# Performance work log

Measured on AMD Instinct MI355X. Metric: run time of the kernel, lower is better.

## Reference

```python
"""Hybrid bidirectional encoder trunk: DEPTH interleaved layers, applied with the same weights to two request groups.

Layer l uses token mixer (l mod 2): even layers use dilated sliding-window attention (LongNet-style
mixture of dilations, denominator-weighted merge), odd layers use banded windowed grouped-query attention
with a learned per-head sink logit. Each mixer branch is widened Mamba-block style with a SiLU gate path.
Both use ALiBi. Every layer is adaLN-modulated by a per-sequence conditioning vector and post-normalised
with DeepNorm residual scaling: x <- LN(alpha*x + gate*mixer(x*(1+scale)+shift)).

Inputs : x_prompt (BATCH, SEQ, D_MODEL), x_sample (DEC_BATCH, DEC_SEQ, D_MODEL),
         c_prompt (BATCH, D_MODEL), c_sample (DEC_BATCH, D_MODEL), per-layer weights.
Outputs: (y_prompt (BATCH, SEQ, D_MODEL), y_sample (DEC_BATCH, DEC_SEQ, D_MODEL)).
"""
import jax, jax.numpy as jnp
from jax import lax
import numpy as np

D_MODEL = 1024
BATCH = 4
SEQ = 8192
DEPTH = 4
DEC_BATCH = 8
DEC_SEQ = 4096

N_MIXERS = 2
HEAD_DIM = 64
E_MIX = D_MODEL
A_GROUPS = ((128, 1), (512, 4), (2048, 16))
N_GROUPS_A = len(A_GROUPS)
H_A = E_MIX // HEAD_DIM
BLK_A = 64
QKV_A = 3 * N_GROUPS_A * E_MIX
IN_A = QKV_A + E_MIX
H_B = E_MIX // HEAD_DIM
KV_B = 4
REP_B = H_B // KV_B
WIN_B = 128
BLK_B = 128
DQ_B = H_B * HEAD_DIM
DKV_B = KV_B * HEAD_DIM
IN_B = DQ_B + 2 * DKV_B + E_MIX
N_LAYERS_A = (DEPTH + 1) // 2
N_LAYERS_B = DEPTH // 2
DEEPNORM_ALPHA = (2.0 * DEPTH) ** 0.25
DEEPNORM_BETA = (8.0 * DEPTH) ** -0.25
LN_EPS = 1e-5


def _alibi_slopes(n):
    return jnp.asarray(2.0 ** (-8.0 * np.arange(1, n + 1) / n), dtype=jnp.float32)


def _layernorm(h, g, b):
    h32 = h.astype(jnp.float32)
    mu = jnp.mean(h32, axis=-1, keepdims=True)
    var = jnp.mean(jnp.square(h32 - mu), axis=-1, keepdims=True)
    return ((h32 - mu) * lax.rsqrt(var + LN_EPS) * g.astype(jnp.float32) + b.astype(jnp.float32)).astype(h.dtype)


def _dilated_group(q, k, v, dil, n_side, slopes):
    """q,k,v: (B,S,H,Dh). Query t attends to t + dil*j, |j| <= n_side. Returns out (B,S,H,Dh) f32, lse (B,S,H)."""
    B, S, H, Dh = q.shape
    L = S // dil
    nb = -(-L // BLK_A)
    Lp = nb * BLK_A

    def to_res(t):
        t = t.reshape(B, L, dil, H, Dh).transpose(0, 2, 1, 3, 4)
        return jnp.pad(t, ((0, 0), (0, 0), (0, Lp - L), (0, 0), (0, 0)))

    def band(t):
        t = jnp.pad(t, ((0, 0), (0, 0), (BLK_A, BLK_A), (0, 0), (0, 0))).reshape(B, dil, nb + 2, BLK_A, H, Dh)
        return jnp.concatenate([t[:, :, :-2], t[:, :, 1:-1], t[:, :, 2:]], axis=3)

    qb = to_res(q).reshape(B, dil, nb, BLK_A, H, Dh)
    kb = band(to_res(k))
    vb = band(to_res(v))
    s = jnp.einsum('bgnqhd,bgnkhd->bgnhqk', qb, kb, preferred_element_type=jnp.float32) * (Dh ** -0.5)
    i = jnp.arange(BLK_A)[:, None]
    j = jnp.arange(3 * BLK_A)[None, :]
    rel = j - BLK_A - i
    kpos = jnp.arange(nb)[:, None, None] * BLK_A + (j - BLK_A)[None]
    valid = (jnp.abs(rel) <= n_side)[None] & (kpos >= 0) & (kpos < L)
    bias = -slopes[:, None, None] * (dil * jnp.abs(rel)).astype(jnp.float32)[None]
    s = jnp.where(valid[:, None], s + bias, -jnp.inf)
    m = jnp.max(s, axis=-1, keepdims=True)
    p = jnp.exp(s - m)
    den = jnp.sum(p, axis=-1, keepdims=True)
    o = jnp.einsum('bgnhqk,bgnkhd->bgnqhd', p / den, vb.astype(jnp.float32))
    lse = (m + jnp.log(den))[..., 0]
    o = o.reshape(B, dil, Lp, H, Dh)[:, :, :L].transpose(0, 2, 1, 3, 4).reshape(B, S, H, Dh)
    lse = lse.transpose(0, 1, 2, 4, 3).reshape(B, dil, Lp, H)[:, :, :L].transpose(0, 2, 1, 3).reshape(B, S, H)
    return o, lse


def _mixer_a(u, w_in, w_out):
    B, S, _ = u.shape
    proj = u @ w_in
    qkv = proj[..., :QKV_A].reshape(B, S, N_GROUPS_A, 3, H_A, HEAD_DIM)
    z = proj[..., QKV_A:]
    slopes = _alibi_slopes(H_A)
    outs, lses = [], []
    for g, (win, dil) in enumerate(A_GROUPS):
        o, l = _dilated_group(qkv[:, :, g, 0], qkv[:, :, g, 1], qkv[:, :, g, 2], dil, win // (2 * dil), slopes)
        outs.append(o)
        lses.append(l)
    wts = jax.nn.softmax(jnp.stack(lses), axis=0)[..., None]
    att = jnp.sum(wts * jnp.stack(outs), axis=0).reshape(B, S, E_MIX).astype(u.dtype)
    return (att * jax.nn.silu(z)) @ w_out


def _mixer_b(u, w_in, w_out, sink):
    B, S, _ = u.shape
    nb = S // BLK_B
    proj = u @ w_in
    q = proj[..., :DQ_B].reshape(B, nb, BLK_B, KV_B, REP_B, HEAD_DIM)
    k = proj[..., DQ_B:DQ_B + DKV_B].reshape(B, S, KV_B, HEAD_DIM)
    v = proj[..., DQ_B + DKV_B:DQ_B + 2 * DKV_B].reshape(B, S, KV_B, HEAD_DIM)
    z = proj[..., DQ_B + 2 * DKV_B:]

    def band(t):
        t = jnp.pad(t, ((0, 0), (BLK_B, BLK_B), (0, 0), (0, 0))).reshape(B, nb + 2, BLK_B, KV_B, HEAD_DIM)
        return jnp.concatenate([t[:, :-2], t[:, 1:-1], t[:, 2:]], axis=2)

    kb, vb = band(k), band(v)
    s = jnp.einsum('bnqgrd,bnkgd->bngrqk', q, kb, preferred_element_type=jnp.float32) * (HEAD_DIM ** -0.5)
    i = jnp.arange(BLK_B)[:, None]
    j = jnp.arange(3 * BLK_B)[None, :]
    rel = j - BLK_B - i
    kpos = jnp.arange(nb)[:, None, None] * BLK_B + (j - BLK_B)[None]
    valid = (jnp.abs(rel) <= WIN_B)[None] & (kpos >= 0) & (kpos < S)
    slopes = _alibi_slopes(H_B).reshape(KV_B, REP_B)
    bias = -slopes[:, :, None, None] * jnp.abs(rel).astype(jnp.float32)
    s = jnp.where(valid[:, None, None], s + bias, -jnp.inf)
    snk = sink.astype(jnp.float32).reshape(KV_B, REP_B)[:, :, None, None]
    m = jnp.maximum(jnp.max(s, axis=-1, keepdims=True), snk)
    p = jnp.exp(s - m)
    den = jnp.sum(p, axis=-1, keepdims=True) + jnp.exp(snk - m)
    o = jnp.einsum('bngrqk,bnkgd->bnqgrd', p / den, vb.astype(jnp.float32))
    o = o.reshape(B, S, E_MIX).astype(u.dtype)
    return (o * jax.nn.silu(z)) @ w_out


def _trunk(x, c, w_mod, b_mod, ln_g, ln_b, w_in_a, w_out_a, w_in_b, w_out_b, sink_b):
    for l in range(DEPTH):
        mod = jax.nn.silu(c) @ w_mod[l] + b_mod[l]
        shift, scale, gate = jnp.split(mod[:, None, :], 3, axis=-1)
        u = x * (1 + scale) + shift
        if l % N_MIXERS == 0:
            y = _mixer_a(u, w_in_a[l // N_MIXERS], w_out_a[l // N_MIXERS])
        else:
            y = _mixer_b(u, w_in_b[l // N_MIXERS], w_out_b[l // N_MIXERS], sink_b[l // N_MIXERS])
        x = _layernorm(DEEPNORM_ALPHA * x + gate * y, ln_g[l], ln_b[l])
    return x


def setup_inputs(seed: int = 0) -> dict:
    key = jax.random.key(seed)
    ks = jax.random.split(key, 15)
    f32 = jnp.float32
    d_sc = D_MODEL ** -0.5
    e_sc = E_MIX ** -0.5
    return {
        "x_prompt": jax.random.normal(ks[0], (BATCH, SEQ, D_MODEL), f32),
        "x_sample": jax.random.normal(ks[1], (DEC_BATCH, DEC_SEQ, D_MODEL), f32),
        "c_prompt": jax.random.normal(ks[2], (BATCH, D_MODEL), f32),
        "c_sample": jax.random.normal(ks[3], (DEC_BATCH, D_MODEL), f32),
        "w_mod": jax.random.normal(ks[4], (DEPTH, D_MODEL, 3 * D_MODEL), f32) * (0.5 * d_sc),
        "b_mod": jax.random.normal(ks[5], (DEPTH, 3 * D_MODEL), f32) * 0.01,
        "ln_g": 1.0 + 0.02 * jax.random.normal(ks[6], (DEPTH, D_MODEL), f32),
        "ln_b": 0.02 * jax.random.normal(ks[7], (DEPTH, D_MODEL), f32),
        "w_in_a": jax.random.normal(ks[8], (N_LAYERS_A, D_MODEL, IN_A), f32) * d_sc,
        "w_out_a": jax.random.normal(ks[9], (N_LAYERS_A, E_MIX, D_MODEL), f32) * (e_sc * DEEPNORM_BETA),
        "w_in_b": jax.random.normal(ks[10], (N_LAYERS_B, D_MODEL, IN_B), f32) * d_sc,
        "w_out_b": jax.random.normal(ks[11], (N_LAYERS_B, E_MIX, D_MODEL), f32) * (e_sc * DEEPNORM_BETA),
        "sink_b": jax.random.normal(ks[12], (N_LAYERS_B, H_B), f32),
    }


def reference(x_prompt, x_sample, c_prompt, c_sample, w_mod, b_mod, ln_g, ln_b,
              w_in_a, w_out_a, w_in_b, w_out_b, sink_b):
    y_prompt = _trunk(x_prompt, c_prompt, w_mod, b_mod, ln_g, ln_b, w_in_a, w_out_a, w_in_b, w_out_b, sink_b)
    y_sample = _trunk(x_sample, c_sample, w_mod, b_mod, ln_g, ln_b, w_in_a, w_out_a, w_in_b, w_out_b, sink_b)
    return (y_prompt, y_sample)
```

## Files before the change

### kernel.hip

```cpp
#include <hip/hip_runtime.h>
#include <hip/hip_cooperative_groups.h>
#include <cstdio>
#include <cstdint>
namespace cg = cooperative_groups;
namespace pg8 {
#define PG8_LAS __attribute__((address_space(3)))
typedef unsigned short bf16_t;
typedef short bf16x8 __attribute__((ext_vector_type(8)));
typedef float f32x4 __attribute__((ext_vector_type(4)));
typedef unsigned u32x4 __attribute__((ext_vector_type(4)));
constexpr int BM = 256, BK = 64, HALF = 128, HTB = HALF * BK * 2  , STAGE_BYTES = 8 * HTB, NXCD = 8, WGM = 8;

__host__ __device__ __forceinline__ int lds_byte(int r, int c) { const int st = (r >> 4) * 2 + (c >> 5), rr = r & 15, cc = c & 31, ob = rr * 64 + cc * 2; return st * 1024 + (ob ^ (((ob >> 9) & 1) << 5)); }
__host__ __device__ __forceinline__ void stage_rc(int b, int& R, int& C) { const int st = b / 1024, sb = b % 1024, swz = sb ^ (((sb >> 9) & 1) << 5); R = (st >> 1) * 16 + swz / 64; C = (st & 1) * 32 + (swz % 64) / 2; }
__host__ __device__ __forceinline__ int perm32(int rho) { const int n = rho >> 4, i = rho & 15; return 8 * (i >> 2) + 4 * n + (i & 3); }

struct Unit { int pm, pn; };
struct Gemm { const bf16_t* A; const bf16_t* Bt; int M, N, K; };

struct StaticOrder {
    int nM, nN, nwg, G, c;
    __host__ __device__ void init(int M, int N, int G_, int c_) { nM = M / BM; nN = N / BM; nwg = nM * nN; G = G_; c = c_; }
    __host__ __device__ bool next(int i, Unit& u) const {
        const long L = (long)i * G + c; if (L >= nwg) return false;
// ... 147 lines not shown
            PG8_BAR; PG8_WAIT_L(0); PG8_MMA(1, 0, At, B0); PG8_BAR; PG8_SCHED;
            PG8_STAGE(PG8_SB(0, 1), b2 + hstep, voffB);
            PG8_WAIT_V(6); PG8_BAR; PG8_MMA(1, 1, At, B1); PG8_BAR;
            PG8_LDB(B0, 1, 0); PG8_SCHED; PG8_LDA(At, 1, 0); PG8_STAGE(PG8_SA(0, 1), a2 + hstep, voffA);
            PG8_WAIT_L(8); PG8_BAR; PG8_WAIT_L(0); PG8_MMA(0, 0, At, B0); PG8_BAR; PG8_SCHED;
            PG8_LDB(B1, 1, 1); PG8_STAGE(PG8_SB(1, 0), b3, voffB);
            PG8_BAR; PG8_WAIT_L(0); PG8_MMA(0, 1, At, B1); PG8_BAR;
            PG8_LDA(At, 1, 1); PG8_STAGE(PG8_SA(1, 0), a3, voffA);
            PG8_BAR; PG8_WAIT_L(0); PG8_MMA(1, 0, At, B0); PG8_BAR; PG8_SCHED;
            PG8_STAGE(PG8_SB(1, 1), b3 + hstep, voffB);
            PG8_WAIT_V(6); PG8_BAR; PG8_MMA(1, 1, At, B1); PG8_BAR;
            }
        }
        if constexpr (ALIGN_EPI) { if (wr == 0) PG8_BAR; }
        if constexpr (!Epi::AFTER_DRAIN) { E(acc, cur, wr, wc, fr, fq); S.done(cur); }
        if (!has_next) break;
#pragma unroll
        for (int a = 0; a < 2; ++a)
#pragma unroll
            for (int b = 0; b < 2; ++b)
#pragma unroll
                for (int m = 0; m < 4; ++m)
#pragma unroll
                    for (int n = 0; n < 2; ++n) acc[a][b][m][n] = (f32x4){0.f, 0.f, 0.f, 0.f};
        cur = nxt; cA = nA; cB = nB; ++ui;
        if constexpr (ALIGN_EPI) { if (wr == 1) PG8_BAR; }
    }
    PG8_WAIT_V(0);
    if constexpr (!ALIGN_EPI) { if (wr == 0) PG8_BAR; }
    PG8_BAR;
    if constexpr (Epi::AFTER_DRAIN) { E.fused(acc, cur, wr, wc, fr, fq, lds, wid, lane); S.done(cur); }
#undef PG8_SA
#undef PG8_SB
#undef PG8_STAGE
#undef PG8_LDA
#undef PG8_LDB
#undef PG8_MMA
#undef PG8_WAIT_V
#undef PG8_WAIT_L
#undef PG8_BAR
#undef PG8_SCHED
}
}
constexpr int DM = 1024, NTOK = 65536, NPROMPT = 32768, NB = 12, DEPTH = 4;
constexpr int IN_A = 10240, IN_B = 2560;
constexpr int CH_A = 8192, NCH_A = 8, CH_B = 32768, NCH_B = 2;
constexpr float LN_EPS = 1e-5f;
constexpr float LOG2E = 1.4426950408889634f;
constexpr float CSCALE = 0.125f * LOG2E;
constexpr size_t MiB = 1u << 20;
constexpr size_t WS_MOD = 0, CTL_ZERO_BYTES = 1 * MiB;
constexpr size_t WS_BAR = 640 * 1024;
constexpr size_t WS_WINA = 2 * MiB;
constexpr size_t WS_WOUTA = 42 * MiB;
constexpr size_t WS_WINB = 46 * MiB;
constexpr size_t WS_WOUTB = 56 * MiB;
constexpr size_t WS_U = 64 * MiB;
constexpr size_t WS_ATT = 192 * MiB;
constexpr size_t WS_PROJ = 320 * MiB;
constexpr size_t WS_END = 480 * MiB;
constexpr int LDS_BYTES = 147456;
constexpr int NWAVES = 8;

#define LAS __attribute__((address_space(3)))
typedef unsigned short bf16_t;
typedef short bf16x8 __attribute__((ext_vector_type(8)));
typedef short s16x4 __attribute__((ext_vector_type(4)));
typedef float f32x4 __attribute__((ext_vector_type(4)));
typedef float f32x2 __attribute__((ext_vector_type(2)));
typedef unsigned u32x4 __attribute__((ext_vector_type(4)));
typedef unsigned u32x2 __attribute__((ext_vector_type(2)));
typedef __bf16 bf16x2_t __attribute__((ext_vector_type(2)));
typedef short v4i16_t __attribute__((ext_vector_type(4)));

__device__ __forceinline__ unsigned cvtpk(float lo, float hi) { f32x2 v = {lo, hi}; bf16x2_t b = __builtin_convertvector(v, bf16x2_t); return __builtin_bit_cast(unsigned, b); }
__device__ __forceinline__ float bf_lo(unsigned w) { return __uint_as_float(w << 16); }
__device__ __forceinline__ float bf_hi(unsigned w) { return __uint_as_float(w & 0xffff0000u); }
__device__ __forceinline__ float silu_f(float z) { return z / (1.f + __expf(-z)); }
__device__ __forceinline__ int batch_of_row(int row) { return row < NPROMPT ? (row >> 13) : 4 + ((row - NPROMPT) >> 12); }
__device__ __forceinline__ float wave_sum(float v) {
#pragma unroll
    for (int o = 1; o < 64; o <<= 1) v += __shfl_xor(v, o);
    return v;
}

#define XB_TMO      128
#define XB_XCNT(j)  (256  + 64 * (j))
#define XB_XSUB(j)  (1280 + 64 * (j))
#define XB_XGEN(j)  (2304 + 64 * (j))
#define XB_TOP      3328
#define XB_TOPGEN   3392
#define XCD_BAR_WORDS 3456
#define XB_SPIN_CAP (1u << 18)

__device__ __forceinline__ unsigned xb_ld(unsigned* p)              { return __hip_atomic_load(p, __ATOMIC_RELAXED, __HIP_MEMORY_SCOPE_AGENT); }
__device__ __forceinline__ unsigned xb_add(unsigned* p, unsigned v) { return __hip_atomic_fetch_add(p, v, __ATOMIC_RELAXED, __HIP_MEMORY_SCOPE_AGENT); }
__device__ __forceinline__ unsigned xb_xcc_id() { return (unsigned)__builtin_amdgcn_s_getreg((3 << 11) | 20) & 0xFu; }
#define XB_SPIN(cond, bar) do { unsigned _sp = 0; while (cond) { __builtin_amdgcn_s_sleep(1); \
    if ((++_sp & 255u) == 0u) { if (xb_ld(&(bar)[XB_TMO])) break; if (_sp > XB_SPIN_CAP) { atomicAdd(&(bar)[XB_TMO], 1u); break; } } } } while (0)

struct XcdBarrier {
    unsigned* bar; unsigned x;
    volatile LAS unsigned* st;
};

__device__ __forceinline__ XcdBarrier xcd_barrier_post(unsigned* bar, volatile LAS unsigned* st) {
    XcdBarrier b; b.bar = bar; b.x = xb_xcc_id(); b.st = st;
    if (threadIdx.x == 0) (void)xb_add(&bar[XB_XCNT(b.x)], 1u);
    return b;
}
__device__ __forceinline__ void xcd_barrier_complete(unsigned* bar, unsigned x, unsigned& nloc, unsigned& nx) {
    const unsigned G = gridDim.x * gridDim.y * gridDim.z;
    unsigned sum, cnt, mine, sp = 0u;
    for (;;) {
        sum = 0u; cnt = 0u; mine = 0u;
#pragma unroll
        for (unsigned j = 0; j < 16; ++j) { const unsigned c = xb_ld(&bar[XB_XCNT(j)]); sum += c; cnt += (c > 0u) ? 1u : 0u; mine = (j == x) ? c : mine; }
        if (sum == G) break;
        __builtin_amdgcn_s_sleep(1);
        if ((++sp & 255u) == 0u) { if (xb_ld(&bar[XB_TMO])) break; if (sp > XB_SPIN_CAP) { atomicAdd(&bar[XB_TMO], 1u); break; } }
    }
    nloc = mine > 0u ? mine : 1u; nx = cnt > 0u ? cnt : 1u;
}

__device__ __forceinline__ void xcd_barrier(const XcdBarrier& b) {
    asm volatile("s_waitcnt vmcnt(0)" ::: "memory");
    __syncthreads();
    if (threadIdx.x == 0) {
        unsigned* bar = b.bar;
        __builtin_amdgcn_s_waitcnt(0);
        unsigned nloc = b.st[0], nx = b.st[1];
        if (nloc == 0u) { xcd_barrier_complete(bar, b.x, nloc, nx); b.st[0] = nloc; b.st[1] = nx; }
        const unsigned old = xb_add(&bar[XB_XSUB(b.x)], 1u);
        const unsigned gen = old / nloc;
        if (old + 1u == (gen + 1u) * nloc) {
            __builtin_amdgcn_fence(__ATOMIC_RELEASE, "agent");
            asm volatile("s_waitcnt vmcnt(0)" ::: "memory");
            const unsigned og = xb_add(&bar[XB_TOP], 1u);
            const unsigned tg = og / nx;
            if (og + 1u == (tg + 1u) * nx) xb_add(&bar[XB_TOPGEN], 1u);
            else XB_SPIN(xb_ld(&bar[XB_TOPGEN]) == tg, bar);
            __builtin_amdgcn_fence(__ATOMIC_ACQUIRE, "agent");
            xb_add(&bar[XB_XGEN(b.x)], 1u);
            asm volatile("s_waitcnt vmcnt(0)" ::: "memory");
        } else {
            XB_SPIN(xb_ld(&bar[XB_XGEN(b.x)]) == gen, bar);
            __builtin_amdgcn_fence(__ATOMIC_ACQUIRE, "agent");
            asm volatile("s_waitcnt vmcnt(0)" ::: "memory");
        }
    }
    __syncthreads();
}

template <int D_, int NS, int QSTEP, int NSTEPS>
__device__ __forceinline__ void group_pass(const bf16_t* __restrict__ Pq, const bf16_t* __restrict__ Pk, const bf16_t* __restrict__ Pv, int pitch, int S, int t0, int tq,
                                           float slope2, LAS unsigned char* vl, int lane, float& m, float& l, f32x4 (&o)[4]) {
    const int i = lane & 15, g = lane >> 4;
    bf16x8 qb[2];
#pragma unroll
    for (int s = 0; s < 2; ++s) qb[s] = *(const bf16x8*)(Pq + (size_t)tq * pitch + 8 * g + 32 * s);
    const float relbase = (float)(-NS + 4 * g - QSTEP * i);
    const int lo_i = -(tq / D_), hi_i = (S - 1 - tq) / D_;
    const float lo = (float)(lo_i > -NS ? lo_i : -NS), hi = (float)(hi_i < NS ? hi_i : NS);
    const int vk = lane >> 3, vc = lane & 7;
    const bf16_t* kp = Pk + 8 * g;
    const bf16_t* vp = Pv + 8 * vc;
    LAS unsigned char* vw = vl + vk * 160 + vc * 16;
    LAS unsigned char* vb = vl + (4 * g + ((lane & 15) >> 2)) * 160 + 8 * (lane & 3);
    bf16x8 kn[2][2]; u32x4 vn[4];
#define ATT_LOAD(st_) do { \
        _Pragma("unroll") for (int t_ = 0; t_ < 2; ++t_) { int tk = t0 + D_ * (32 * (st_) + 16 * t_ + i - NS); tk = tk < 0 ? 0 : (tk > S - 1 ? S - 1 : tk); \
            _Pragma("unroll") for (int s = 0; s < 2; ++s) kn[t_][s] = *(const bf16x8*)(kp + (size_t)tk * pitch + 32 * s); } \
        _Pragma("unroll") for (int c = 0; c < 4; ++c) { int tk = t0 + D_ * (32 * (st_) + 8 * c + vk - NS); tk = tk < 0 ? 0 : (tk > S - 1 ? S - 1 : tk); \
            vn[c] = *(const u32x4*)(vp + (size_t)tk * pitch); } } while (0)
    ATT_LOAD(0);
#pragma unroll 1
    for (int st = 0; st < NSTEPS; ++st) {
        bf16x8 kc[2][2]; u32x4 vcur[4];
#pragma unroll
        for (int t_ = 0; t_ < 2; ++t_)
#pragma unroll
            for (int s = 0; s < 2; ++s) kc[t_][s] = kn[t_][s];
#pragma unroll
        for (int c = 0; c < 4; ++c) vcur[c] = vn[c];
        if (st + 1 < NSTEPS) ATT_LOAD(st + 1);
#pragma unroll
        for (int c = 0; c < 4; ++c) *(LAS u32x4*)(vw + c * 1280) = vcur[c];
        f32x4 sa[2];
#pragma unroll
        for (int t_ = 0; t_ < 2; ++t_) {
            sa[t_] = __builtin_amdgcn_mfma_f32_16x16x32_bf16(kc[t_][0], qb[0], (f32x4){0.f, 0.f, 0.f, 0.f}, 0, 0, 0);
            sa[t_] = __builtin_amdgcn_mfma_f32_16x16x32_bf16(kc[t_][1], qb[1], sa[t_], 0, 0, 0);
        }
        const float rb = relbase + (float)(32 * st);
        float sc[8];
#pragma unroll
        for (int t_ = 0; t_ < 2; ++t_)
#pragma unroll
            for (int r = 0; r < 4; ++r) {
                const float relf = rb + (float)(16 * t_ + r);
                const float v = fmaf(-slope2, fabsf(relf), sa[t_][r] * CSCALE);
                sc[4 * t_ + r] = (relf >= lo && relf <= hi) ? v : -1e30f;
            }
        float mx = fmaxf(fmaxf(fmaxf(sc[0], sc[1]), fmaxf(sc[2], sc[3])), fmaxf(fmaxf(sc[4], sc[5]), fmaxf(sc[6], sc[7])));
        mx = fmaxf(mx, __shfl_xor(mx, 16)); mx = fmaxf(mx, __shfl_xor(mx, 32));
        const float mn = fmaxf(m, mx), alpha = __builtin_amdgcn_exp2f(m - mn); m = mn;
        float ps = 0.f;
#pragma unroll
        for (int k = 0; k < 8; ++k) { sc[k] = __builtin_amdgcn_exp2f(sc[k] - mn); ps += sc[k]; }
        l = l * alpha + ps;
#pragma unroll
        for (int n = 0; n < 4; ++n) o[n] = o[n] * alpha;
        u32x4 pw; pw.x = cvtpk(sc[0], sc[1]); pw.y = cvtpk(sc[2], sc[3]); pw.z = cvtpk(sc[4], sc[5]); pw.w = cvtpk(sc[6], sc[7]);
        const bf16x8 pb = __builtin_bit_cast(bf16x8, pw);
#pragma unroll
        for (int n = 0; n < 4; ++n) {
            const s16x4 v0 = __builtin_bit_cast(s16x4, __builtin_amdgcn_ds_read_tr16_b64_v4i16((LAS v4i16_t*)(vb + n * 32)));
            const s16x4 v1 = __builtin_bit_cast(s16x4, __builtin_amdgcn_ds_read_tr16_b64_v4i16((LAS v4i16_t*)(vb + n * 32 + 2560)));
            const bf16x8 va = (bf16x8){v0[0], v0[1], v0[2], v0[3], v1[0], v1[1], v1[2], v1[3]};
            o[n] = __builtin_amdgcn_mfma_f32_16x16x32_bf16(va, pb, o[n], 0, 0, 0);
        }
    }
#undef ATT_LOAD
}

__device__ __forceinline__ void attn_store(const bf16_t* __restrict__ Pz, int pitch, int tq, bf16_t* __restrict__ orow0  , int lane, float l, const f32x4 (&o)[4]) {
    const int g = lane >> 4;
    float lt = l + __shfl_xor(l, 16); lt = lt + __shfl_xor(lt, 32);
    const float inv = 1.f / lt;
#pragma unroll
    for (int n = 0; n < 4; ++n) {
        const u32x2 zw = *(const u32x2*)(Pz + (size_t)tq * pitch + 16 * n + 4 * g);
        const float a0 = o[n][0] * inv * silu_f(bf_lo(zw.x)), a1 = o[n][1] * inv * silu_f(bf_hi(zw.x));
        const float a2 = o[n][2] * inv * silu_f(bf_lo(zw.y)), a3 = o[n][3] * inv * silu_f(bf_hi(zw.y));
        u32x2 w; w.x = cvtpk(a0, a1); w.y = cvtpk(a2, a3);
        *(u32x2*)(orow0 + (size_t)tq * 1024 + 16 * n + 4 * g) = w;
    }
}

__device__ __forceinline__ void attn_a_phase(const bf16_t* P, bf16_t* A, int S, LAS unsigned char* lds, int wave, int lane_in) {
    int lane = lane_in; asm volatile("" : "+v"(lane));
    LAS unsigned char* vl = lds + wave * 5120;
    for (int bu = blockIdx.x; bu < 256; bu += gridDim.x) {
        const int tile = bu >> 3, hp = bu & 7;
#pragma unroll 1
        for (int it = 0; it < 4; ++it) {
            const int idx = it * 8 + wave, h = 2 * hp + (idx >> 4), res = idx & 15;
            const int tc = tile * 256 + res, seq0 = (tc / S) * S, t0 = tc - seq0, tq = t0 + 16 * (lane & 15);
            const bf16_t* Ps = P + (size_t)seq0 * IN_A + h * 64;
            const float slope = __builtin_amdgcn_exp2f(-0.5f * (float)(h + 1)) * LOG2E;
            float m = -1e30f, l = 0.f; f32x4 o[4];
#pragma unroll
            for (int n = 0; n < 4; ++n) o[n] = (f32x4){0.f, 0.f, 0.f, 0.f};
            group_pass<1, 64, 16, 12>(Ps, Ps + 1024, Ps + 2048, IN_A, S, t0, tq, slope, vl, lane, m, l, o);
            group_pass<4, 64, 4, 6>(Ps + 3072, Ps + 4096, Ps + 5120, IN_A, S, t0, tq, slope * 4.f, vl, lane, m, l, o);
            group_pass<16, 64, 1, 5>(Ps + 6144, Ps + 7168, Ps + 8192, IN_A, S, t0, tq, slope * 16.f, vl, lane, m, l, o);
            attn_store(Ps + 9216, IN_A, tq, A + (size_t)seq0 * 1024 + h * 64, lane, l, o);
        }
    }
}
__device__ __forceinline__ void attn_b_phase(const bf16_t* P, bf16_t* A, int S, const float* sink, LAS unsigned char* lds, int wave, int lane_in) {
    int lane = lane_in; asm volatile("" : "+v"(lane));
    LAS unsigned char* vl = lds + wave * 5120;
    for (int bu = blockIdx.x; bu < 256; bu += gridDim.x) {
        const int tile = bu >> 1, hh = bu & 1;
#pragma unroll 1
        for (int it = 0; it < 16; ++it) {
            const int idx = it * 8 + wave, h = 8 * hh + (idx >> 4), sub = idx & 15;
            const int tc = tile * 256 + 16 * sub, seq0 = (tc / S) * S, t0 = tc - seq0, tq = t0 + (lane & 15);
            const bf16_t* Ps = P + (size_t)seq0 * IN_B;
            const float slope = __builtin_amdgcn_exp2f(-0.5f * (float)(h + 1)) * LOG2E;
            float m = sink[h] * LOG2E, l = (lane < 16) ? 1.f : 0.f; f32x4 o[4];
#pragma unroll
            for (int n = 0; n < 4; ++n) o[n] = (f32x4){0.f, 0.f, 0.f, 0.f};
            group_pass<1, 128, 1, 9>(Ps + h * 64, Ps + 1024 + (h >> 2) * 64, Ps + 1280 + (h >> 2) * 64, IN_B, S, t0, tq, slope, vl, lane, m, l, o);
            attn_store(Ps + 1536 + h * 64, IN_B, tq, A + (size_t)seq0 * 1024 + h * 64, lane, l, o);
        }
    }
}

__device__ __forceinline__ unsigned f2bf(float f) { unsigned u = __builtin_bit_cast(unsigned, f); return (u + 0x7fffu + ((u >> 16) & 1u)) >> 16; }
__device__ __forceinline__ unsigned pk2(float lo, float hi) { return f2bf(lo) | (f2bf(hi) << 16); }
__device__ __forceinline__ void transpose_item(const float* __restrict__ W, int K, int N, bf16_t* __restrict__ WT, LAS float* scr, int item, int lane) {
    const int nblk = N / 32, kb = item / nblk, nb = item % nblk, k0 = 64 * kb, n0 = 32 * nb;
#pragma unroll 8
    for (int i = 0; i < 32; ++i) { const int kk = 2 * i + (lane >> 5); scr[kk * 33 + (lane & 31)] = W[(size_t)(k0 + kk) * N + n0 + (lane & 31)]; }
    asm volatile("s_waitcnt lgkmcnt(0)" ::: "memory");
    const int c = lane & 7;
#pragma unroll
    for (int j = 0; j < 4; ++j) { const int n = (lane >> 3) + 8 * j; const LAS float* s = scr + (8 * c) * 33 + n;
        u32x4 o; o.x = pk2(s[0 * 33], s[1 * 33]); o.y = pk2(s[2 * 33], s[3 * 33]); o.z = pk2(s[4 * 33], s[5 * 33]); o.w = pk2(s[6 * 33], s[7 * 33]);
        *(u32x4*)(WT + (size_t)(n0 + n) * K + k0 + 8 * c) = o; }
    asm volatile("s_waitcnt lgkmcnt(0)" ::: "memory");
}

struct Args {
    const float *x_prompt, *x_sample, *c_prompt, *c_sample, *w_mod, *b_mod, *ln_g, *ln_b, *w_in_a, *w_out_a, *w_in_b, *w_out_b, *sink_b;
    float* out; unsigned char* ws; int ph_lo, ph_hi;
};

__global__ void __launch_bounds__(NWAVES * 64, 2) mk_fwd(Args a) {
    extern __shared__ __attribute__((aligned(16))) unsigned char lds_raw[];
    LAS unsigned char* lds = (LAS unsigned char*)lds_raw;
    cg::grid_group grid = cg::this_grid();
    const int tid = threadIdx.x, lane = tid & 63, wave = __builtin_amdgcn_readfirstlane(tid >> 6);
    const int G = gridDim.x, gw = blockIdx.x * NWAVES + wave, NGW = G * NWAVES;
    unsigned char* ws = a.ws;
    float* mod = (float*)(ws + WS_MOD);
    bf16_t* WinA = (bf16_t*)(ws + WS_WINA); bf16_t* WoutA = (bf16_t*)(ws + WS_WOUTA); bf16_t* WinB = (bf16_t*)(ws + WS_WINB); bf16_t* WoutB = (bf16_t*)(ws + WS_WOUTB);
    bf16_t* U = (bf16_t*)(ws + WS_U); bf16_t* ATT = (bf16_t*)(ws + WS_ATT); bf16_t* PROJ = (bf16_t*)(ws + WS_PROJ);
    volatile LAS unsigned* bst = (volatile LAS unsigned*)(lds + 131072 + 64);
    if (tid < 2) bst[tid] = 0u;
    __syncthreads();
    XcdBarrier bar; bar.bar = (unsigned*)(ws + WS_BAR); bar.x = 0; bar.st = bst;
    if (a.ph_hi - a.ph_lo > 1) bar = xcd_barrier_post((unsigned*)(ws + WS_BAR), bst);
    int pc = 0;
#define RUN() (a.ph_lo <= pc && pc < a.ph_hi)
#define SEAM() do { if (a.ph_lo <= pc && pc + 1 < a.ph_hi) { if (pc == 0) grid.sync(); else xcd_barrier(bar); } ++pc; } while (0)

    if (RUN()) {
        LAS float* scr = (LAS float*)(lds + wave * 16384);
        constexpr int I_INA = 16 * (IN_A / 32), I_OUT = 16 * 32, I_INB = 16 * (IN_B / 32);
        constexpr int NITEMS = 2 * I_INA + 2 * I_OUT + 2 * I_INB + 2 * I_OUT;
        for (int it = gw; it < NITEMS; it += NGW) {
            int r = it;
            if (r < 2 * I_INA) { const int li = r / I_INA; transpose_item(a.w_in_a + (size_t)li * DM * IN_A, DM, IN_A, WinA + (size_t)li * IN_A * DM, scr, r % I_INA, lane); continue; } r -= 2 * I_INA;
            if (r < 2 * I_OUT) { const int li = r / I_OUT; transpose_item(a.w_out_a + (size_t)li * DM * DM, DM, DM, WoutA + (size_t)li * DM * DM, scr, r % I_OUT, lane); continue; } r -= 2 * I_OUT;
            if (r < 2 * I_INB) { const int li = r / I_INB; transpose_item(a.w_in_b + (size_t)li * DM * IN_B, DM, IN_B, WinB + (size_t)li * IN_B * DM, scr, r % I_INB, lane); continue; } r -= 2 * I_INB;
            { const int li = r / I_OUT; transpose_item(a.w_out_b + (size_t)li * DM * DM, DM, DM, WoutB + (size_t)li * DM * DM, scr, r % I_OUT, lane); }
        }
        __syncthreads();
        LAS float* sc = (LAS float*)lds;
        for (int item = blockIdx.x; item < 192; item += G) {
            const int l = item / 48, r = item % 48, cgp = r >> 3, ks = r & 7;
            __syncthreads();
            for (int e = tid; e < NB * 128; e += NWAVES * 64) { const int b = e >> 7, k = ks * 128 + (e & 127);
                const float cv = b < 4 ? a.c_prompt[b * DM + k] : a.c_sample[(b - 4) * DM + k]; sc[e] = silu_f(cv); }
            __syncthreads();
            const int col = cgp * 512 + tid;
            float acc[NB];
#pragma unroll
            for (int b = 0; b < NB; ++b) acc[b] = 0.f;
            const float* wp = a.w_mod + ((size_t)l * DM + ks * 128) * 3072 + col;
#pragma unroll 4
            for (int k = 0; k < 128; ++k) { const float w = wp[(size_t)k * 3072];
#pragma unroll
                for (int b = 0; b < NB; ++b) acc[b] = fmaf(sc[b * 128 + k], w, acc[b]); }
            const float bias = (ks == 0) ? a.b_mod[l * 3072 + col] : 0.f;
#pragma unroll
            for (int b = 0; b < NB; ++b) atomicAdd(mod + ((size_t)l * NB + b) * 3072 + col, acc[b] + bias);
        }
    }
    SEAM();

    if (RUN()) {
        for (int row = gw; row < NTOK; row += NGW) {
            const int b = batch_of_row(row);
            const float* xr = row < NPROMPT ? a.x_prompt + (size_t)row * DM : a.x_sample + (size_t)(row - NPROMPT) * DM;
            const float* mp = mod + (size_t)b * 3072;
#pragma unroll
            for (int j = 0; j < 4; ++j) { const int c = 4 * lane + 256 * j;
                const f32x4 xv = *(const f32x4*)(xr + c), sh = *(const f32x4*)(mp + c), scl = *(const f32x4*)(mp + 1024 + c);
                const f32x4 uv = xv * (scl + 1.f) + sh;
                u32x2 w; w.x = cvtpk(uv[0], uv[1]); w.y = cvtpk(uv[2], uv[3]);
                *(u32x2*)(U + (size_t)row * DM + c) = w; }
        }
    }
    SEAM();

#pragma unroll 1
    for (int l = 0; l < DEPTH; ++l) {
        const bool isA = (l & 1) == 0; const int li = l >> 1;
        const int nch = isA ? NCH_A : NCH_B, chrows = isA ? CH_A : CH_B, ncols = isA ? IN_A : IN_B;
        const bf16_t* Win = isA ? WinA + (size_t)li * IN_A * DM : WinB + (size_t)li * IN_B * DM;
        const bf16_t* Wout = isA ? WoutA + (size_t)li * DM * DM : WoutB + (size_t)li * DM * DM;
#pragma unroll 1
        for (int c = 0; c < nch; ++c) {
            if (RUN()) {
                pg8::Gemm g{U + (size_t)c * chrows * DM, Win, chrows, ncols, DM}; pg8::StaticOrder S; S.init(chrows, ncols, G, (int)blockIdx.x);
                pg8::EpiBf16<0> E{PROJ, ncols, nullptr, 0, 0, 1.f};
#ifndef NO_GEMM_IN
                pg8::gemm_phase<pg8::EpiBf16<0>, pg8::StaticOrder, true, true>(lds, g, S, E);
#endif
            }
            SEAM();
            if (RUN()) {
                const int row0 = c * chrows; const int S_ = row0 < NPROMPT ? 8192 : 4096;
#ifndef NO_ATT
                if (isA) attn_a_phase(PROJ, ATT + (size_t)row0 * DM, S_, lds, wave, lane);
                else attn_b_phase(PROJ, ATT + (size_t)row0 * DM, S_, a.sink_b + li * 16, lds, wave, lane);
#endif
            }
            SEAM();
        }
        if (RUN()) {
            pg8::Gemm g{ATT, Wout, NTOK, DM, DM}; pg8::StaticOrder S; S.init(NTOK, DM, G, (int)blockIdx.x);
            pg8::EpiRes E{l == 0 ? a.x_prompt : a.out, l == 0 ? a.x_sample : a.out + (size_t)NPROMPT * DM, a.out, mod + (size_t)l * NB * 3072 + 2048, 1.681792830507429f};
#ifndef NO_GEMM_OUT
            pg8::gemm_phase<pg8::EpiRes, pg8::StaticOrder, true, true>(lds, g, S, E);
#endif
        }
        SEAM();
        if (RUN()) {
            const float* gam = a.ln_g + l * DM; const float* bet = a.ln_b + l * DM;
            for (int row = gw; row < NTOK; row += NGW) {
                float* xr = a.out + (size_t)row * DM;
                f32x4 v[4]; float s = 0.f;
#pragma unroll
                for (int j = 0; j < 4; ++j) { v[j] = *(const f32x4*)(xr + 4 * lane + 256 * j); s += (v[j][0] + v[j][1]) + (v[j][2] + v[j][3]); }
                const float mean = wave_sum(s) * (1.f / DM); float s2 = 0.f;
#pragma unroll
                for (int j = 0; j < 4; ++j) { v[j] = v[j] - mean; s2 += (v[j][0] * v[j][0] + v[j][1] * v[j][1]) + (v[j][2] * v[j][2] + v[j][3] * v[j][3]); }
                const float rstd = 1.f / sqrtf(wave_sum(s2) * (1.f / DM) + LN_EPS);
                const int b = batch_of_row(row);
                const float* mp = mod + ((size_t)(l + 1) * NB + b) * 3072;
#pragma unroll
                for (int j = 0; j < 4; ++j) { const int cc = 4 * lane + 256 * j;
                    const f32x4 xo = v[j] * rstd * *(const f32x4*)(gam + cc) + *(const f32x4*)(bet + cc);
                    *(f32x4*)(xr + cc) = xo;
                    if (l + 1 < DEPTH) { const f32x4 sh = *(const f32x4*)(mp + cc), scl = *(const f32x4*)(mp + 1024 + cc); const f32x4 uv = xo * (scl + 1.f) + sh;
                        u32x2 w; w.x = cvtpk(uv[0], uv[1]); w.y = cvtpk(uv[2], uv[3]); *(u32x2*)(U + (size_t)row * DM + cc) = w; } }
            }
        }
        SEAM();
    }
#undef RUN
#undef SEAM
}

constexpr int N_PHASES = 2 + 2 * (2 * NCH_A + 2) + 2 * (2 * NCH_B + 2);
#ifndef ONE_LAUNCH
#define ONE_LAUNCH 1
#endif

extern "C" void kernel_launch(void* const* d_in, const int* in_sizes, int n_in, void* d_out, int out_size, void* d_ws, size_t ws_size, hipStream_t stream) {
    static int grid = 0;
    if (grid == 0) {
        if (n_in != 13 || out_size != NTOK * DM || ws_size < WS_END) { fprintf(stderr, "kernel_launch: unexpected shapes (n_in %d, out %d, ws %zu)\n", n_in, out_size, ws_size); grid = -1; return; }
        int dev = 0, cus = 0, per_cu = 0;
        (void)hipGetDevice(&dev); (void)hipDeviceGetAttribute(&cus, hipDeviceAttributeMultiprocessorCount, dev);
        if (hipFuncSetAttribute((const void*)mk_fwd, hipFuncAttributeMaxDynamicSharedMemorySize, LDS_BYTES) != hipSuccess) { fprintf(stderr, "kernel_launch: hipFuncSetAttribute failed\n"); grid = -1; return; }
        if (hipOccupancyMaxActiveBlocksPerMultiprocessor(&per_cu, (const void*)mk_fwd, NWAVES * 64, LDS_BYTES) != hipSuccess || per_cu < 1) per_cu = 1;
        (void)hipGetLastError();
        if (cus <= 0) cus = 256;
        grid = cus * per_cu;
    }
    if (grid < 0) return;
    (void)hipMemsetAsync((char*)d_ws + WS_MOD, 0, CTL_ZERO_BYTES, stream);
    Args a{};
    a.x_prompt = (const float*)d_in[0]; a.x_sample = (const float*)d_in[1]; a.c_prompt = (const float*)d_in[2]; a.c_sample = (const float*)d_in[3];
    a.w_mod = (const float*)d_in[4]; a.b_mod = (const float*)d_in[5]; a.ln_g = (const float*)d_in[6]; a.ln_b = (const float*)d_in[7];
    a.w_in_a = (const float*)d_in[8]; a.w_out_a = (const float*)d_in[9]; a.w_in_b = (const float*)d_in[10]; a.w_out_b = (const float*)d_in[11]; a.sink_b = (const float*)d_in[12];
    a.out = (float*)d_out; a.ws = (unsigned char*)d_ws;
#if ONE_LAUNCH
    a.ph_lo = 0; a.ph_hi = N_PHASES;
    void* params[] = {&a};
    hipError_t e = hipLaunchCooperativeKernel((const void*)mk_fwd, dim3(grid), dim3(NWAVES * 64), params, LDS_BYTES, stream);
    if (e != hipSuccess) fprintf(stderr, "kernel_launch: cooperative launch failed: %s (grid %d)\n", hipGetErrorString(e), grid);
#else
    for (int k = 0; k < N_PHASES; ++k) { a.ph_lo = k; a.ph_hi = k + 1; hipLaunchKernelGGL(mk_fwd, dim3(grid), dim3(NWAVES * 64), LDS_BYTES, stream, a); }
#endif
}
```

Measured before the change: 8.219 ms.

## Stage shared K/V windows in LDS for dense attention passes

The dilation-1 group of mixer A and the GQA window of mixer B now have each workgroup stage a contiguous K/V window into LDS once. All waves then read their keys from that tile instead of each wave re-fetching overlapping K/V rows from global memory. Work is redistributed: A uses one head per work unit over 512 units, and B uses one KV head per unit, so the four query heads sharing that KV head reuse the staged tile. This adds block-wide barriers and larger LDS use per unit, and it splits the A accumulation state across two iterations, which may raise register pressure.

```diff
diff --git a/kernel.hip b/kernel.hip
--- a/kernel.hip
+++ b/kernel.hip
@@ -323,6 +323,35 @@
     __syncthreads();
 }
 
+__device__ __forceinline__ void sm_step(const f32x4 (&sa)[2], float rb, float lo, float hi, float slope2, LAS unsigned char* vb, float& m, float& l, f32x4 (&o)[4]) {
+    float sc[8];
+#pragma unroll
+    for (int t_ = 0; t_ < 2; ++t_)
+#pragma unroll
+        for (int r = 0; r < 4; ++r) {
+            const float relf = rb + (float)(16 * t_ + r);
+            const float v = fmaf(-slope2, fabsf(relf), sa[t_][r] * CSCALE);
+            sc[4 * t_ + r] = (relf >= lo && relf <= hi) ? v : -1e30f;
+        }
+    float mx = fmaxf(fmaxf(fmaxf(sc[0], sc[1]), fmaxf(sc[2], sc[3])), fmaxf(fmaxf(sc[4], sc[5]), fmaxf(sc[6], sc[7])));
+    mx = fmaxf(mx, __shfl_xor(mx, 16)); mx = fmaxf(mx, __shfl_xor(mx, 32));
+    const float mn = fmaxf(m, mx), alpha = __builtin_amdgcn_exp2f(m - mn); m = mn;
+    float ps = 0.f;
+#pragma unroll
+    for (int k = 0; k < 8; ++k) { sc[k] = __builtin_amdgcn_exp2f(sc[k] - mn); ps += sc[k]; }
+    l = l * alpha + ps;
+#pragma unroll
+    for (int n = 0; n < 4; ++n) o[n] = o[n] * alpha;
+    u32x4 pw; pw.x = cvtpk(sc[0], sc[1]); pw.y = cvtpk(sc[2], sc[3]); pw.z = cvtpk(sc[4], sc[5]); pw.w = cvtpk(sc[6], sc[7]);
+    const bf16x8 pb = __builtin_bit_cast(bf16x8, pw);
+#pragma unroll
+    for (int n = 0; n < 4; ++n) {
+        const s16x4 v0 = __builtin_bit_cast(s16x4, __builtin_amdgcn_ds_read_tr16_b64_v4i16((LAS v4i16_t*)(vb + n * 32)));
+        const s16x4 v1 = __builtin_bit_cast(s16x4, __builtin_amdgcn_ds_read_tr16_b64_v4i16((LAS v4i16_t*)(vb + n * 32 + 2560)));
+        const bf16x8 va = (bf16x8){v0[0], v0[1], v0[2], v0[3], v1[0], v1[1], v1[2], v1[3]};
+        o[n] = __builtin_amdgcn_mfma_f32_16x16x32_bf16(va, pb, o[n], 0, 0, 0);
+    }
+}
 template <int D_, int NS, int QSTEP, int NSTEPS>
 __device__ __forceinline__ void group_pass(const bf16_t* __restrict__ Pq, const bf16_t* __restrict__ Pk, const bf16_t* __restrict__ Pv, int pitch, int S, int t0, int tq,
                                            float slope2, LAS unsigned char* vl, int lane, float& m, float& l, f32x4 (&o)[4]) {
@@ -363,36 +392,44 @@
             sa[t_] = __builtin_amdgcn_mfma_f32_16x16x32_bf16(kc[t_][0], qb[0], (f32x4){0.f, 0.f, 0.f, 0.f}, 0, 0, 0);
             sa[t_] = __builtin_amdgcn_mfma_f32_16x16x32_bf16(kc[t_][1], qb[1], sa[t_], 0, 0, 0);
         }
-        const float rb = relbase + (float)(32 * st);
-        float sc[8];
-#pragma unroll
-        for (int t_ = 0; t_ < 2; ++t_)
-#pragma unroll
-            for (int r = 0; r < 4; ++r) {
-                const float relf = rb + (float)(16 * t_ + r);
-                const float v = fmaf(-slope2, fabsf(relf), sa[t_][r] * CSCALE);
-                sc[4 * t_ + r] = (relf >= lo && relf <= hi) ? v : -1e30f;
-            }
-        float mx = fmaxf(fmaxf(fmaxf(sc[0], sc[1]), fmaxf(sc[2], sc[3])), fmaxf(fmaxf(sc[4], sc[5]), fmaxf(sc[6], sc[7])));
-        mx = fmaxf(mx, __shfl_xor(mx, 16)); mx = fmaxf(mx, __shfl_xor(mx, 32));
-        const float mn = fmaxf(m, mx), alpha = __builtin_amdgcn_exp2f(m - mn); m = mn;
-        float ps = 0.f;
-#pragma unroll
-        for (int k = 0; k < 8; ++k) { sc[k] = __builtin_amdgcn_exp2f(sc[k] - mn); ps += sc[k]; }
-        l = l * alpha + ps;
-#pragma unroll
-        for (int n = 0; n < 4; ++n) o[n] = o[n] * alpha;
-        u32x4 pw; pw.x = cvtpk(sc[0], sc[1]); pw.y = cvtpk(sc[2], sc[3]); pw.z = cvtpk(sc[4], sc[5]); pw.w = cvtpk(sc[6], sc[7]);
-        const bf16x8 pb = __builtin_bit_cast(bf16x8, pw);
-#pragma unroll
-        for (int n = 0; n < 4; ++n) {
-            const s16x4 v0 = __builtin_bit_cast(s16x4, __builtin_amdgcn_ds_read_tr16_b64_v4i16((LAS v4i16_t*)(vb + n * 32)));
-            const s16x4 v1 = __builtin_bit_cast(s16x4, __builtin_amdgcn_ds_read_tr16_b64_v4i16((LAS v4i16_t*)(vb + n * 32 + 2560)));
-            const bf16x8 va = (bf16x8){v0[0], v0[1], v0[2], v0[3], v1[0], v1[1], v1[2], v1[3]};
-            o[n] = __builtin_amdgcn_mfma_f32_16x16x32_bf16(va, pb, o[n], 0, 0, 0);
-        }
+        sm_step(sa, relbase + (float)(32 * st), lo, hi, slope2, vb, m, l, o);
     }
 #undef ATT_LOAD
+}
+constexpr int KROW = 144, VROW = 160, WROWS = 416;
+constexpr int WIN_K = 0, WIN_V = WROWS * KROW, WIN_BYTES = WROWS * (KROW + VROW);
+template <int NS, int QSTEP, int NSTEPS>
+__device__ __forceinline__ void group_pass_lds(const bf16_t* __restrict__ Pq, int pitch, int S, int tq, float slope2, LAS unsigned char* Kl, LAS unsigned char* Vl,
+                                               int lane, float& m, float& l, f32x4 (&o)[4]) {
+    const int i = lane & 15, g = lane >> 4;
+    bf16x8 qb[2];
+#pragma unroll
+    for (int s = 0; s < 2; ++s) qb[s] = *(const bf16x8*)(Pq + (size_t)tq * pitch + 8 * g + 32 * s);
+    const float relbase = (float)(-NS + 4 * g - QSTEP * i);
+    const int lo_i = -tq, hi_i = S - 1 - tq;
+    const float lo = (float)(lo_i > -NS ? lo_i : -NS), hi = (float)(hi_i < NS ? hi_i : NS);
+    LAS unsigned char* kb = Kl + i * KROW + 16 * g;
+    LAS unsigned char* vb = Vl + (4 * g + ((lane & 15) >> 2)) * VROW + 8 * (lane & 3);
+#pragma unroll 1
+    for (int st = 0; st < NSTEPS; ++st) {
+        f32x4 sa[2];
+#pragma unroll
+        for (int t_ = 0; t_ < 2; ++t_) {
+            const bf16x8 k0 = *(LAS bf16x8*)(kb + (32 * st + 16 * t_) * KROW), k1 = *(LAS bf16x8*)(kb + (32 * st + 16 * t_) * KROW + 64);
+            sa[t_] = __builtin_amdgcn_mfma_f32_16x16x32_bf16(k0, qb[0], (f32x4){0.f, 0.f, 0.f, 0.f}, 0, 0, 0);
+            sa[t_] = __builtin_amdgcn_mfma_f32_16x16x32_bf16(k1, qb[1], sa[t_], 0, 0, 0);
+        }
+        sm_step(sa, relbase + (float)(32 * st), lo, hi, slope2, vb + 32 * st * VROW, m, l, o);
+    }
+}
+__device__ __forceinline__ void stage_window(const bf16_t* __restrict__ Pk, const bf16_t* __restrict__ Pv, int pitch, int S, int w0, LAS unsigned char* lds, int tid) {
+    u32x4 kr[7], vr[7];
+#pragma unroll
+    for (int j = 0; j < 7; ++j) { const int e = tid + 512 * j, row = e >> 3, ch = e & 7; int tk = w0 + row; tk = tk < 0 ? 0 : (tk > S - 1 ? S - 1 : tk);
+        if (e < WROWS * 8) { kr[j] = *(const u32x4*)(Pk + (size_t)tk * pitch + ch * 8); vr[j] = *(const u32x4*)(Pv + (size_t)tk * pitch + ch * 8); } }
+#pragma unroll
+    for (int j = 0; j < 7; ++j) { const int e = tid + 512 * j, row = e >> 3, ch = e & 7;
+        if (e < WROWS * 8) { *(LAS u32x4*)(lds + WIN_K + row * KROW + ch * 16) = kr[j]; *(LAS u32x4*)(lds + WIN_V + row * VROW + ch * 16) = vr[j]; } }
 }
 
 __device__ __forceinline__ void attn_store(const bf16_t* __restrict__ Pz, int pitch, int tq, bf16_t* __restrict__ orow0  , int lane, float l, const f32x4 (&o)[4]) {
@@ -409,42 +446,53 @@
     }
 }
 
-__device__ __forceinline__ void attn_a_phase(const bf16_t* P, bf16_t* A, int S, LAS unsigned char* lds, int wave, int lane_in) {
-    int lane = lane_in; asm volatile("" : "+v"(lane));
+__device__ __forceinline__ void attn_a_phase(const bf16_t* P, bf16_t* A, int S, LAS unsigned char* lds, int wave, int lane_in, int tid_in) {
+    int lane = lane_in, tid = tid_in; asm volatile("" : "+v"(lane), "+v"(tid));
     LAS unsigned char* vl = lds + wave * 5120;
-    for (int bu = blockIdx.x; bu < 256; bu += gridDim.x) {
-        const int tile = bu >> 3, hp = bu & 7;
+    for (int bu = blockIdx.x; bu < 512; bu += gridDim.x) {
+        const int tile = bu >> 4, h = bu & 15;
+        const int tc0 = tile * 256, seq0 = (tc0 / S) * S, T = tc0 - seq0;
+        const bf16_t* Ps = P + (size_t)seq0 * IN_A + h * 64;
+        const float slope = __builtin_amdgcn_exp2f(-0.5f * (float)(h + 1)) * LOG2E;
+        __syncthreads();
+        stage_window(Ps + 1024, Ps + 2048, IN_A, S, T - 64, lds, tid);
+        __syncthreads();
+        float m[2], l[2]; f32x4 o[2][4];
+#pragma unroll
+        for (int it = 0; it < 2; ++it) {
+            const int res = wave + 8 * it, tq = T + res + 16 * (lane & 15);
+            m[it] = -1e30f; l[it] = 0.f;
+#pragma unroll
+            for (int n = 0; n < 4; ++n) o[it][n] = (f32x4){0.f, 0.f, 0.f, 0.f};
+            group_pass_lds<64, 16, 12>(Ps, IN_A, S, tq, slope, lds + WIN_K + res * KROW, lds + WIN_V + res * VROW, lane, m[it], l[it], o[it]);
+        }
+        __syncthreads();
+#pragma unroll
+        for (int it = 0; it < 2; ++it) {
+            const int res = wave + 8 * it, t0 = T + res, tq = t0 + 16 * (lane & 15);
+            group_pass<4, 64, 4, 6>(Ps + 3072, Ps + 4096, Ps + 5120, IN_A, S, t0, tq, slope * 4.f, vl, lane, m[it], l[it], o[it]);
+            group_pass<16, 64, 1, 5>(Ps + 6144, Ps + 7168, Ps + 8192, IN_A, S, t0, tq, slope * 16.f, vl, lane, m[it], l[it], o[it]);
+            attn_store(Ps + 9216, IN_A, tq, A + (size_t)seq0 * 1024 + h * 64, lane, l[it], o[it]);
+        }
+    }
+}
+__device__ __forceinline__ void attn_b_phase(const bf16_t* P, bf16_t* A, int S, const float* sink, LAS unsigned char* lds, int wave, int lane_in, int tid_in) {
+    int lane = lane_in, tid = tid_in; asm volatile("" : "+v"(lane), "+v"(tid));
+    for (int bu = blockIdx.x; bu < 1024; bu += gridDim.x) {
+        const int tile = bu >> 2, kvh = bu & 3;
+        const int tc0 = tile * 128, seq0 = (tc0 / S) * S, T = tc0 - seq0;
+        const bf16_t* Ps = P + (size_t)seq0 * IN_B;
+        __syncthreads();
+        stage_window(Ps + 1024 + kvh * 64, Ps + 1280 + kvh * 64, IN_B, S, T - 128, lds, tid);
+        __syncthreads();
 #pragma unroll 1
         for (int it = 0; it < 4; ++it) {
-            const int idx = it * 8 + wave, h = 2 * hp + (idx >> 4), res = idx & 15;
-            const int tc = tile * 256 + res, seq0 = (tc / S) * S, t0 = tc - seq0, tq = t0 + 16 * (lane & 15);
-            const bf16_t* Ps = P + (size_t)seq0 * IN_A + h * 64;
-            const float slope = __builtin_amdgcn_exp2f(-0.5f * (float)(h + 1)) * LOG2E;
-            float m = -1e30f, l = 0.f; f32x4 o[4];
-#pragma unroll
-            for (int n = 0; n < 4; ++n) o[n] = (f32x4){0.f, 0.f, 0.f, 0.f};
-            group_pass<1, 64, 16, 12>(Ps, Ps + 1024, Ps + 2048, IN_A, S, t0, tq, slope, vl, lane, m, l, o);
-            group_pass<4, 64, 4, 6>(Ps + 3072, Ps + 4096, Ps + 5120, IN_A, S, t0, tq, slope * 4.f, vl, lane, m, l, o);
-            group_pass<16, 64, 1, 5>(Ps + 6144, Ps + 7168, Ps + 8192, IN_A, S, t0, tq, slope * 16.f, vl, lane, m, l, o);
-            attn_store(Ps + 9216, IN_A, tq, A + (size_t)seq0 * 1024 + h * 64, lane, l, o);
-        }
-    }
-}
-__device__ __forceinline__ void attn_b_phase(const bf16_t* P, bf16_t* A, int S, const float* sink, LAS unsigned char* lds, int wave, int lane_in) {
-    int lane = lane_in; asm volatile("" : "+v"(lane));
-    LAS unsigned char* vl = lds + wave * 5120;
-    for (int bu = blockIdx.x; bu < 256; bu += gridDim.x) {
-        const int tile = bu >> 1, hh = bu & 1;
-#pragma unroll 1
-        for (int it = 0; it < 16; ++it) {
-            const int idx = it * 8 + wave, h = 8 * hh + (idx >> 4), sub = idx & 15;
-            const int tc = tile * 256 + 16 * sub, seq0 = (tc / S) * S, t0 = tc - seq0, tq = t0 + (lane & 15);
-            const bf16_t* Ps = P + (size_t)seq0 * IN_B;
+            const int h = kvh * 4 + it, sub = wave, t0 = T + 16 * sub, tq = t0 + (lane & 15);
             const float slope = __builtin_amdgcn_exp2f(-0.5f * (float)(h + 1)) * LOG2E;
             float m = sink[h] * LOG2E, l = (lane < 16) ? 1.f : 0.f; f32x4 o[4];
 #pragma unroll
             for (int n = 0; n < 4; ++n) o[n] = (f32x4){0.f, 0.f, 0.f, 0.f};
-            group_pass<1, 128, 1, 9>(Ps + h * 64, Ps + 1024 + (h >> 2) * 64, Ps + 1280 + (h >> 2) * 64, IN_B, S, t0, tq, slope, vl, lane, m, l, o);
+            group_pass_lds<128, 1, 9>(Ps + h * 64, IN_B, S, tq, slope, lds + WIN_K + 16 * sub * KROW, lds + WIN_V + 16 * sub * VROW, lane, m, l, o);
             attn_store(Ps + 1536 + h * 64, IN_B, tq, A + (size_t)seq0 * 1024 + h * 64, lane, l, o);
         }
     }
@@ -558,8 +606,8 @@
             if (RUN()) {
                 const int row0 = c * chrows; const int S_ = row0 < NPROMPT ? 8192 : 4096;
 #ifndef NO_ATT
-                if (isA) attn_a_phase(PROJ, ATT + (size_t)row0 * DM, S_, lds, wave, lane);
-                else attn_b_phase(PROJ, ATT + (size_t)row0 * DM, S_, a.sink_b + li * 16, lds, wave, lane);
+                if (isA) attn_a_phase(PROJ, ATT + (size_t)row0 * DM, S_, lds, wave, lane, tid);
+                else attn_b_phase(PROJ, ATT + (size_t)row0 * DM, S_, a.sink_b + li * 16, lds, wave, lane, tid);
 #endif
             }
             SEAM();
```

Result: faster. 7.459 ms (-9.2%).
